# Optimization experiments

Hardware: AMD Instinct MI355X
Metric: run time of the kernel (lower is better)

The kernel has to match this reference:

```python
"""Hybrid decoder trunk: DEPTH layers of one pre-RMSNorm mixer sub-layer with two parallel
causal token-mixer branches (chunkwise multi-scale retention, differential attention with
ALiBi and QK-norm), each widened with a SiLU gate path, projected to D_MODEL, merged by
per-channel sigmoid gates computed from the normalised input, then one output projection.

Inputs:
  x               (BATCH, SEQ, D_MODEL)          residual stream
  norm_g          (DEPTH, D_MODEL)               pre-RMSNorm gains
  w_in            (DEPTH, D_MODEL, N_IN)         single combined input projection
  ret_norm_g      (DEPTH, RET_V)                 retention per-head output norm gains
  ret_w_o         (DEPTH, RET_V, D_MODEL)        retention branch -> D_MODEL
  diff_q_norm_g   (DEPTH, DIFF_DK)               QK-norm gain for queries
  diff_k_norm_g   (DEPTH, DIFF_DK)               QK-norm gain for keys
  diff_lq1/lk1/lq2/lk2 (DEPTH, DIFF_DK)          lambda re-parameterisation vectors
  diff_sub_norm_g (DEPTH, DIFF_V)                differential attention per-head output norm gains
  diff_w_o        (DEPTH, DIFF_V, D_MODEL)       diff-attention branch -> D_MODEL
  w_out           (DEPTH, D_MODEL, D_MODEL)      single output projection
Output: (BATCH, SEQ, D_MODEL)
"""
import math
import jax, jax.numpy as jnp
from jax import lax
import numpy as np

D_MODEL = 1024
BATCH = 4
SEQ = 4096
DEPTH = 2

RET_HEADS = 8
RET_DK = 64
RET_DV = 128
RET_CHUNK = 128
DIFF_HEADS = 8
DIFF_DK = 64
DIFF_DV = 2 * DIFF_DK
Q_BLOCK = 128
EPS = 1e-6

RET_QK = RET_HEADS * RET_DK
RET_V = RET_HEADS * RET_DV
DIFF_QK = DIFF_HEADS * 2 * DIFF_DK
DIFF_V = DIFF_HEADS * DIFF_DV
IN_SPLITS = (RET_QK, RET_QK, RET_V, RET_V, DIFF_QK, DIFF_QK, DIFF_V, DIFF_V, D_MODEL, D_MODEL)
N_IN = 2 * RET_QK + 2 * RET_V + 2 * DIFF_QK + 2 * DIFF_V + 2 * D_MODEL


def rms_norm(x, g):
    xf = x.astype(jnp.float32)
    xf = xf * lax.rsqrt(jnp.mean(xf * xf, axis=-1, keepdims=True) + EPS)
    return xf * g.astype(jnp.float32)


def retention(q, k, v):
    """Chunkwise-recurrent multi-scale retention. q,k: (B,S,H,dk), v: (B,S,H,dv)."""
    B, S, H, dk = q.shape
    dv = v.shape[-1]
    C = RET_CHUNK
    n = S // C
    log_gamma = jnp.log1p(-jnp.exp2(-5.0 - jnp.arange(H, dtype=jnp.float32)))
    pos = jnp.arange(C, dtype=jnp.float32)
    rel = pos[:, None] - pos[None, :]
    inner_decay = jnp.where(rel >= 0, jnp.exp(jnp.maximum(rel, 0.0)[None] * log_gamma[:, None, None]), 0.0)
    q_decay = jnp.exp((pos + 1.0)[None] * log_gamma[:, None])
    k_decay = jnp.exp((C - 1.0 - pos)[None] * log_gamma[:, None])
    chunk_decay = jnp.exp(C * log_gamma)

    def to_chunks(t):
        return t.astype(jnp.float32).reshape(B, n, C, H, t.shape[-1]).transpose(1, 0, 3, 2, 4)

    qc = to_chunks(q)
    kc = to_chunks(k) * (dk ** -0.5)
    vc = to_chunks(v)

    def step(state, inp):
        qi, ki, vi = inp
        scores = jnp.einsum('bhnd,bhmd->bhnm', qi, ki) * inner_decay
        out = (jnp.einsum('bhnm,bhme->bhne', scores, vi)
               + jnp.einsum('bhnd,bhde->bhne', qi, state) * q_decay[..., None])
        state = (state * chunk_decay[:, None, None]
                 + jnp.einsum('bhmd,bhme->bhde', ki * k_decay[..., None], vi))
        return state, out

    state0 = jnp.zeros((B, H, dk, dv), jnp.float32)
    _, out = lax.scan(step, state0, (qc, kc, vc))
    return out.transpose(1, 0, 3, 2, 4).reshape(B, S, H, dv)


def diff_attention(q, k, v, lam):
    """Causal differential attention with ALiBi. q,k: (B,S,H,2,dk), v: (B,S,H,dv)."""
    B, S, H, _, dk = q.shape
    slopes = jnp.exp2(-8.0 * jnp.arange(1, H + 1, dtype=jnp.float32) / H)
    q = q.astype(jnp.float32) * (dk ** -0.5)
    k = k.astype(jnp.float32)
    v = v.astype(jnp.float32)
    outs = []
    for i in range(S // Q_BLOCK):
        start, end = i * Q_BLOCK, (i + 1) * Q_BLOCK
        qb = q[:, start:end]
        kb = k[:, :end]
        vb = v[:, :end]
        dist = (jnp.arange(start, end)[:, None] - jnp.arange(end)[None, :]).astype(jnp.float32)
        s = jnp.einsum('bqhjd,bkhjd->bhjqk', qb, kb) - slopes[None, :, None, None, None] * dist
        s = jnp.where(dist >= 0, s, -jnp.inf)
        p = jax.nn.softmax(s, axis=-1)
        a = p[:, :, 0] - lam * p[:, :, 1]
        outs.append(jnp.einsum('bhqk,bkhe->bqhe', a, vb))
    return jnp.concatenate(outs, axis=1)


def setup_inputs(seed: int = 0) -> dict:
    key = jax.random.key(seed)
    ks = jax.random.split(key, 15)
    f32 = jnp.float32
    n = lambda k, s: jax.random.normal(k, s, f32)
    return {
        "x": n(ks[0], (BATCH, SEQ, D_MODEL)),
        "norm_g": 1.0 + 0.02 * n(ks[1], (DEPTH, D_MODEL)),
        "w_in": n(ks[2], (DEPTH, D_MODEL, N_IN)) * D_MODEL ** -0.5,
        "ret_norm_g": 1.0 + 0.02 * n(ks[3], (DEPTH, RET_V)),
        "ret_w_o": n(ks[4], (DEPTH, RET_V, D_MODEL)) * RET_V ** -0.5,
        "diff_q_norm_g": 1.0 + 0.02 * n(ks[5], (DEPTH, DIFF_DK)),
        "diff_k_norm_g": 1.0 + 0.02 * n(ks[6], (DEPTH, DIFF_DK)),
        "diff_lq1": 0.1 * n(ks[7], (DEPTH, DIFF_DK)),
        "diff_lk1": 0.1 * n(ks[8], (DEPTH, DIFF_DK)),
        "diff_lq2": 0.1 * n(ks[9], (DEPTH, DIFF_DK)),
        "diff_lk2": 0.1 * n(ks[10], (DEPTH, DIFF_DK)),
        "diff_sub_norm_g": 1.0 + 0.02 * n(ks[11], (DEPTH, DIFF_V)),
        "diff_w_o": n(ks[12], (DEPTH, DIFF_V, D_MODEL)) * DIFF_V ** -0.5,
        "w_out": n(ks[13], (DEPTH, D_MODEL, D_MODEL)) * D_MODEL ** -0.5,
    }


def reference(x, norm_g, w_in, ret_norm_g, ret_w_o, diff_q_norm_g, diff_k_norm_g,
              diff_lq1, diff_lk1, diff_lq2, diff_lk2, diff_sub_norm_g, diff_w_o, w_out):
    B, S, _ = x.shape
    split_idx = [int(v) for v in np.cumsum(IN_SPLITS)[:-1]]
    for l in range(DEPTH):
        h = rms_norm(x, norm_g[l]).astype(x.dtype)
        z = jnp.einsum('bsd,dn->bsn', h, w_in[l])
        (q_r, k_r, v_r, gate_r, q_d, k_d, v_d, gate_d,
         mg_r, mg_d) = jnp.split(z, split_idx, axis=-1)

        o_r = retention(q_r.reshape(B, S, RET_HEADS, RET_DK),
                        k_r.reshape(B, S, RET_HEADS, RET_DK),
                        v_r.reshape(B, S, RET_HEADS, RET_DV))
        o_r = rms_norm(o_r, ret_norm_g[l].reshape(RET_HEADS, RET_DV)).reshape(B, S, RET_V)
        o_r = (o_r * jax.nn.silu(gate_r.astype(jnp.float32))).astype(x.dtype)
        y_r = jnp.einsum('bse,ed->bsd', o_r, ret_w_o[l])

        lam_init = 0.8 - 0.6 * math.exp(-0.3 * l)
        lam = (jnp.exp(jnp.sum(diff_lq1[l].astype(jnp.float32) * diff_lk1[l].astype(jnp.float32)))
               - jnp.exp(jnp.sum(diff_lq2[l].astype(jnp.float32) * diff_lk2[l].astype(jnp.float32)))
               + lam_init)
        qd = rms_norm(q_d.reshape(B, S, DIFF_HEADS, 2, DIFF_DK), diff_q_norm_g[l])
        kd = rms_norm(k_d.reshape(B, S, DIFF_HEADS, 2, DIFF_DK), diff_k_norm_g[l])
        o_d = diff_attention(qd, kd, v_d.reshape(B, S, DIFF_HEADS, DIFF_DV), lam)
        o_d = rms_norm(o_d, diff_sub_norm_g[l].reshape(DIFF_HEADS, DIFF_DV)) * (1.0 - lam_init)
        o_d = (o_d.reshape(B, S, DIFF_V) * jax.nn.silu(gate_d.astype(jnp.float32))).astype(x.dtype)
        y_d = jnp.einsum('bse,ed->bsd', o_d, diff_w_o[l])

        m = jax.nn.sigmoid(mg_r) * y_r + jax.nn.sigmoid(mg_d) * y_d
        x = (x + jnp.einsum('bsd,de->bse', m, w_out[l])).astype(x.dtype)
    return x
```

## Files before the change

### kernel.hip

```cpp
#include <hip/hip_runtime.h>
#include <cstdio>
#include <cstdint>
#include <cstddef>

constexpr int DM = 1024, BATCH = 4, SEQ = 4096, DEPTH = 2, T = BATCH * SEQ, NIN = 9216;
constexpr float EPS = 1e-6f;
constexpr float LOG2E = 1.4426950408889634f;

typedef unsigned short bf16;
typedef short bf16x8 __attribute__((ext_vector_type(8)));
typedef float f32x4 __attribute__((ext_vector_type(4)));
typedef unsigned u32x4 __attribute__((ext_vector_type(4)));
#define LAS __attribute__((address_space(3)))
#define GAS __attribute__((address_space(1)))

__device__ __forceinline__ float bf2f(bf16 v) { return __uint_as_float(((unsigned)v) << 16); }
__device__ __forceinline__ unsigned f2bf_u(float f) { unsigned u = __float_as_uint(f); return (u + 0x7fffu + ((u >> 16) & 1u)) >> 16; }
__device__ __forceinline__ bf16 f2bf(float f) { return (bf16)f2bf_u(f); }
__device__ __forceinline__ unsigned pk2(float lo, float hi) { return f2bf_u(lo) | (f2bf_u(hi) << 16); }
typedef float f32x2_t __attribute__((ext_vector_type(2))); typedef __bf16 bf16x2_t __attribute__((ext_vector_type(2)));
__device__ __forceinline__ unsigned cvt_pk_bf16(float lo, float hi) { f32x2_t v = {lo, hi}; bf16x2_t b = __builtin_convertvector(v, bf16x2_t); return __builtin_bit_cast(unsigned, b); }
__device__ __forceinline__ float fast_sigmoid(float v) { return __builtin_amdgcn_rcpf(1.0f + __builtin_amdgcn_exp2f(-v * LOG2E)); }
__device__ __forceinline__ float lo_bf(unsigned w) { return __uint_as_float(w << 16); }
__device__ __forceinline__ float hi_bf(unsigned w) { return __uint_as_float(w & 0xffff0000u); }
// ... 291 lines not shown
    __device__ __forceinline__ bool next(int i, pg8::Unit& u) const {
        if (i >= 1) return false;
        int pm, pn; pg8::tile_of(c, 64, 4, pm, pn); u.pm = pm; u.pn = pn; u.kind = K_OUT; u.a = Mb + (size_t)pm * TSTEP; u.b = Wout + (size_t)pn * TSTEP; return true;
    }
};


namespace att {
typedef float f32x16 __attribute__((ext_vector_type(16)));
typedef short s16x4 __attribute__((ext_vector_type(4)));
typedef short v4i16_t __attribute__((ext_vector_type(4)));
constexpr int SLOT_OFF = 65536, SLOT_BYTES = 32768, V_OFF = 16384;
__device__ __forceinline__ int crow(int r, int hi) { return (r & 3) + 8 * (r >> 2) + 4 * hi; }
__device__ __forceinline__ s16x4 vtr(LAS const unsigned char* p) { return __builtin_bit_cast(s16x4, __builtin_amdgcn_ds_read_tr16_b64_v4i16((LAS v4i16_t*)p)); }
#define ATT_MFMA(a, b, c) __builtin_amdgcn_mfma_f32_32x32x16_bf16(a, b, c, 0, 0, 0)

__device__ __forceinline__ void attn_unit(LAS unsigned char* lds, const unsigned char* ws, const int b, const int h, const int qb, const float lam, const float omli, const float* __restrict__ gsub, const int win) {
    int tid_ = threadIdx.x; asm volatile("" : "+v"(tid_));
    const int tid = tid_, lane = tid & 63, r32 = lane & 31, hi = lane >> 5, w = __builtin_amdgcn_readfirstlane(tid >> 6), rg = w & 3, kg = w >> 2;
    const bf16* QD = (const bf16*)(ws + WS_QD); const bf16* KD = (const bf16*)(ws + WS_KD); const bf16* VD = (const bf16*)(ws + WS_VD); bf16* SGD = (bf16*)(ws + WS_SGD);
    const size_t tb = (size_t)b * SEQ; const int q0 = qb * 128, NT = (q0 + 128) / 64;
    const int T0 = (q0 > win ? q0 - win : 0) >> 6;
#pragma unroll
    for (int k = 0; k < 4; ++k) { const int p = 4 * kg + k; const bf16* src = QD + (tb + q0 + 32 * rg + r32) * 1024 + h * 128 + (p >> 2) * 64 + (p & 3) * 16 + hi * 8;
        __builtin_amdgcn_global_load_lds((const unsigned*)src, (LAS unsigned*)(lds + rg * 8192 + p * 1024), 16, 0, 0); }
    const bf16* ksrc = KD + (tb + lane) * 1024 + h * 128 + (w & 7) * 8;
    const bf16* vsrc = VD + (tb + 16 * (w & 3) + (lane >> 2)) * 1024 + h * 128 + (w >> 2) * 32 + (lane & 3) * 8;
#define ATT_STAGE(t, slot) do { _Pragma("unroll") for (int rr = 0; rr < 2; ++rr) { \
        __builtin_amdgcn_global_load_lds((const unsigned*)(ksrc + (size_t)(t) * 65536 + rr * 64), (LAS unsigned*)(lds + SLOT_OFF + (slot) * SLOT_BYTES + (rr * 8 + w) * 1024), 16, 0, 0); \
        __builtin_amdgcn_global_load_lds((const unsigned*)(vsrc + (size_t)(t) * 65536 + rr * 64), (LAS unsigned*)(lds + SLOT_OFF + (slot) * SLOT_BYTES + V_OFF + (rr * 8 + w) * 1024), 16, 0, 0); } } while (0)
    ATT_STAGE(T0, 0);
    __syncthreads();
    const float slope = __builtin_amdgcn_exp2f(-(float)(h + 1)) * LOG2E;
    const int n = q0 + 32 * rg + r32;
    f32x16 O[2][4];
#pragma unroll
    for (int j = 0; j < 2; ++j)
#pragma unroll
        for (int e = 0; e < 4; ++e)
#pragma unroll
            for (int r = 0; r < 16; ++r) O[j][e][r] = 0.f;
    float lsum[2] = {0.f, 0.f};
    const int qoff = rg * 8192 + lane * 16;
    const int koff = hi * 1024 + (32 * kg + r32) * 16;
    const int voff = V_OFF + 2 * kg * 1024 + ((lane >> 4) & 1) * 32 + (lane & 3) * 8 + (4 * hi + ((lane & 15) >> 2)) * 64;
    for (int t = T0; t < NT; ++t) {
        if (t + 1 < NT) ATT_STAGE(t + 1, (t + 1 - T0) & 1);
        const int k0 = t * 64 + 32 * kg;
        if (k0 <= q0 + 32 * rg + 31) {
            LAS const unsigned char* slot = lds + SLOT_OFF + ((t - T0) & 1) * SLOT_BYTES;
            float sl = slope; asm volatile("" : "+v"(sl));
            const int dn = n - k0 - 4 * hi; const float base = -sl * (float)dn;
            const bool diag = (k0 + 31 > q0 + 32 * rg);
#pragma unroll
            for (int j = 0; j < 2; ++j) {
                f32x16 p0;
#pragma unroll
                for (int r = 0; r < 16; ++r) { const int kc = (r & 3) + 8 * (r >> 2); p0[r] = __builtin_fmaf(sl, (float)kc, base); }
                if (diag) {
#pragma unroll
                    for (int r = 0; r < 16; ++r) { const int kc = (r & 3) + 8 * (r >> 2); if (kc > dn) p0[r] = -INFINITY; }
                }
#pragma unroll
                for (int d0 = 0; d0 < 4; ++d0) {
                    const bf16x8 kf0 = *(LAS const bf16x8*)(slot + koff + (j * 8 + 2 * d0) * 1024);
                    const bf16x8 qf = *(LAS const bf16x8*)(lds + qoff + (j * 4 + d0) * 1024);
                    p0 = ATT_MFMA(kf0, qf, p0);
                }
                float s = 0.f;
#pragma unroll
                for (int r = 0; r < 16; ++r) { p0[r] = __builtin_amdgcn_exp2f(p0[r]); s += p0[r]; }
                lsum[j] += s;
                u32x4 pw[2];
#pragma unroll
                for (int i = 0; i < 4; ++i) { pw[0][i] = cvt_pk_bf16(p0[2 * i], p0[2 * i + 1]); pw[1][i] = cvt_pk_bf16(p0[8 + 2 * i], p0[9 + 2 * i]); }
#pragma unroll
                for (int eb = 0; eb < 4; ++eb)
#pragma unroll
                    for (int ks = 0; ks < 2; ++ks) {
                        const s16x4 vlo = vtr(slot + voff + eb * 4096 + ks * 1024), vhi = vtr(slot + voff + eb * 4096 + ks * 1024 + 512);
                        const bf16x8 vf = (bf16x8){vlo[0], vlo[1], vlo[2], vlo[3], vhi[0], vhi[1], vhi[2], vhi[3]};
                        O[j][eb] = ATT_MFMA(__builtin_bit_cast(bf16x8, pw[ks]), vf, O[j][eb]);
                    }
            }
        }
        __syncthreads();
    }
    lsum[0] += __shfl_xor(lsum[0], 32); lsum[1] += __shfl_xor(lsum[1], 32);
    LAS float* dump = (LAS float*)(lds + rg * 32768);
    LAS float* lx = (LAS float*)(lds + 131072 + rg * 1024);
    if (kg == 1) {
#pragma unroll
        for (int j = 0; j < 2; ++j)
#pragma unroll
            for (int eb = 0; eb < 4; ++eb)
#pragma unroll
                for (int r = 0; r < 16; ++r) dump[((j * 4 + eb) * 16 + r) * 64 + lane] = O[j][eb][r];
        lx[lane] = lsum[0]; lx[64 + lane] = lsum[1];
    }
    asm volatile("s_waitcnt lgkmcnt(0)" ::: "memory");
    __syncthreads();
    if (kg == 0) {
#pragma unroll
        for (int j = 0; j < 2; ++j)
#pragma unroll
            for (int eb = 0; eb < 4; ++eb)
                {
#pragma unroll
                  for (int r = 0; r < 16; ++r) O[j][eb][r] += dump[((j * 4 + eb) * 16 + r) * 64 + lane];
                  asm volatile("s_waitcnt lgkmcnt(0)" : "+v"(O[j][eb]) :: "memory"); }
        lsum[0] += lx[lane]; lsum[1] += lx[64 + lane];
        asm volatile("s_waitcnt lgkmcnt(0)" ::: "memory");
        int r32e = r32; asm volatile("" : "+v"(r32e));
        LAS float* wsf = lx + 128;
        if (hi == 0) { wsf[r32] = 1.0f / lsum[0]; wsf[32 + r32] = lam / lsum[1]; }
        asm volatile("s_waitcnt lgkmcnt(0)" ::: "memory");
        float gv[4];
#pragma unroll
        for (int eb = 0; eb < 4; ++eb) gv[eb] = gsub[h * 128 + eb * 32 + r32e] * omli;
#pragma unroll
        for (int half = 0; half < 2; ++half) {
            bf16 gt[8][4];
#pragma unroll
            for (int r8 = 0; r8 < 8; ++r8) { const bf16* rowp = SGD + (tb + q0 + 32 * rg + crow(half * 8 + r8, hi)) * 1024 + h * 128 + r32e;
#pragma unroll
                for (int eb = 0; eb < 4; ++eb) gt[r8][eb] = rowp[eb * 32]; }
#pragma unroll
            for (int r8 = 0; r8 < 8; ++r8) { const int r = half * 8 + r8; const int qr = crow(r, hi); const float i0 = wsf[qr], i1 = wsf[32 + qr];
                float o[4], ss = 0.f;
#pragma unroll
                for (int eb = 0; eb < 4; ++eb) { o[eb] = O[0][eb][r] * i0 - O[1][eb][r] * i1; ss += o[eb] * o[eb]; }
                ss += __shfl_xor(ss, 1); ss += __shfl_xor(ss, 2); ss += __shfl_xor(ss, 4); ss += __shfl_xor(ss, 8); ss += __shfl_xor(ss, 16);
                const float rs = __builtin_amdgcn_rsqf(ss * (1.0f / 128.0f) + EPS);
                bf16* rowp = SGD + (tb + q0 + 32 * rg + qr) * 1024 + h * 128 + r32e;
#pragma unroll
                for (int eb = 0; eb < 4; ++eb) rowp[eb * 32] = f2bf(o[eb] * rs * gv[eb] * bf2f(gt[r8][eb]));
            }
            asm volatile("" ::: "memory");
        }
    }
    asm volatile("s_waitcnt lgkmcnt(0)" ::: "memory");
    __syncthreads();
#undef ATT_STAGE
}
}

namespace ret {
using att::f32x16; using att::s16x4; using att::crow; using att::vtr;
constexpr int SET = 49152, KT = 0, VI = 16384, OST = 98304, ST = 131072, RED = 147456;
__device__ __forceinline__ void ret_unit(LAS unsigned char* lds, const unsigned char* ws, const int b, const int h, const float* __restrict__ gn) {
    int tid_ = threadIdx.x; asm volatile("" : "+v"(tid_));
    const int tid = tid_, lane = tid & 63, r32 = lane & 31, hi = lane >> 5, w = __builtin_amdgcn_readfirstlane(tid >> 6);
    const int ib = w & 3, eh = w >> 2, dh = w & 1, ebo = w >> 1;
    const bf16* QR = (const bf16*)(ws + WS_QR); const bf16* KR = (const bf16*)(ws + WS_KR); const bf16* VR = (const bf16*)(ws + WS_VR); bf16* SGR = (bf16*)(ws + WS_SGR);
    const size_t tb = (size_t)b * SEQ;
    const float lg = __log2f(1.0f - __builtin_amdgcn_exp2f(-5.0f - (float)h)), gC = __builtin_amdgcn_exp2f(128.0f * lg);
    for (int i = tid; i < 16384 / 16; i += 512) *(LAS u32x4*)(lds + ST + i * 16) = (u32x4){0u, 0u, 0u, 0u};
    f32x16 sblk;
#pragma unroll
    for (int r = 0; r < 16; ++r) sblk[r] = 0.f;
    const int vpat = ((lane >> 4) & 1) * 32 + (lane & 3) * 8 + (4 * hi + ((lane & 15) >> 2)) * 64;
    const int prow = tid >> 4, pcol = (tid & 15) * 8;
    f32x4 gA = *(const f32x4*)(gn + h * 128 + pcol), gB = *(const f32x4*)(gn + h * 128 + pcol + 4);
#define RET_STAGE(c, s) do { const size_t t0_ = tb + (size_t)(c) * 128; LAS unsigned char* sb_ = lds + (s) * SET; \
        _Pragma("unroll") for (int k = 0; k < 2; ++k) { const int p = 2 * w + k, d2 = p >> 3, kg = p & 7; \
            __builtin_amdgcn_global_load_lds((const unsigned*)(KR + (t0_ + 16 * kg + (lane >> 2)) * 512 + h * 64 + d2 * 32 + (lane & 3) * 8), (LAS unsigned*)(sb_ + KT + p * 1024), 16, 0, 0); } \
        _Pragma("unroll") for (int k = 0; k < 4; ++k) { const int p = 4 * w + k, eg = p >> 3, kg = p & 7; \
            __builtin_amdgcn_global_load_lds((const unsigned*)(VR + (t0_ + 16 * kg + (lane >> 2)) * 1024 + h * 128 + eg * 32 + (lane & 3) * 8), (LAS unsigned*)(sb_ + VI + p * 1024), 16, 0, 0); } } while (0)
    RET_STAGE(0, 0);
    bf16x8 qn[4];
#pragma unroll
    for (int d0 = 0; d0 < 4; ++d0) qn[d0] = *(const bf16x8*)(QR + (tb + 32 * ib + r32) * 512 + h * 64 + d0 * 16 + hi * 8);
    for (int c = 0; c < SEQ / 128; ++c) {
        const size_t t0 = tb + (size_t)c * 128;
        __syncthreads();
        LAS const unsigned char* sb = lds + (c & 1) * SET;
        u32x4 gt[4];
#pragma unroll
        for (int k = 0; k < 4; ++k) gt[k] = *(const u32x4*)(SGR + (t0 + prow + 32 * k) * 1024 + h * 128 + pcol);
        bf16x8 qf[4];
#pragma unroll
        for (int d0 = 0; d0 < 4; ++d0) qf[d0] = qn[d0];
        if (c + 1 < SEQ / 128) { RET_STAGE(c + 1, (c + 1) & 1);
#pragma unroll
            for (int d0 = 0; d0 < 4; ++d0) qn[d0] = *(const bf16x8*)(QR + (t0 + 128 + 32 * ib + r32) * 512 + h * 64 + d0 * 16 + hi * 8); }
        f32x16 O[2];
#pragma unroll
        for (int eb = 0; eb < 2; ++eb)
#pragma unroll
            for (int r = 0; r < 16; ++r) O[eb][r] = 0.f;
#pragma unroll
        for (int jb = 0; jb < 4; ++jb) {
            if (jb <= ib) {
                f32x16 s;
#pragma unroll
                for (int r = 0; r < 16; ++r) s[r] = 0.f;
#pragma unroll
                for (int d0 = 0; d0 < 4; ++d0) { const bf16x8 kf = *(LAS const bf16x8*)(sb + KT + (d0 >> 1) * 8192 + (32 * jb + r32) * 64 + ((d0 & 1) * 16 + 8 * hi) * 2); s = ATT_MFMA(kf, qf[d0], s); }
                if (jb == ib) {
#pragma unroll
                    for (int r = 0; r < 16; ++r) if (crow(r, hi) > r32) s[r] = 0.f;
                }
                u32x4 pw[2];
#pragma unroll
                for (int i = 0; i < 4; ++i) { pw[0][i] = cvt_pk_bf16(s[2 * i], s[2 * i + 1]); pw[1][i] = cvt_pk_bf16(s[8 + 2 * i], s[9 + 2 * i]); }
#pragma unroll
                for (int eb = 0; eb < 2; ++eb)
#pragma unroll
                    for (int ks = 0; ks < 2; ++ks) { LAS const unsigned char* vp = sb + VI + (2 * eh + eb) * 8192 + (2 * jb + ks) * 1024 + vpat;
                        const s16x4 vlo = vtr(vp), vhi = vtr(vp + 512);
                        O[eb] = ATT_MFMA(__builtin_bit_cast(bf16x8, pw[ks]), ((bf16x8){vlo[0], vlo[1], vlo[2], vlo[3], vhi[0], vhi[1], vhi[2], vhi[3]}), O[eb]); }
            }
        }
#pragma unroll
        for (int eb = 0; eb < 2; ++eb)
#pragma unroll
            for (int d0 = 0; d0 < 4; ++d0) { const bf16x8 sf = *(LAS const bf16x8*)(lds + ST + (32 * (2 * eh + eb) + r32) * 128 + (16 * d0 + 8 * hi) * 2); O[eb] = ATT_MFMA(qf[d0], sf, O[eb]); }
        { f32x16 kv;
#pragma unroll
          for (int r = 0; r < 16; ++r) kv[r] = 0.f;
#pragma unroll
          for (int ks = 0; ks < 8; ++ks) { LAS const unsigned char* kp = sb + KT + dh * 8192 + ks * 1024 + vpat; LAS const unsigned char* vp = sb + VI + ebo * 8192 + ks * 1024 + vpat;
              const s16x4 klo = vtr(kp), khi = vtr(kp + 512), vlo = vtr(vp), vhi = vtr(vp + 512);
              kv = ATT_MFMA(((bf16x8){klo[0], klo[1], klo[2], klo[3], khi[0], khi[1], khi[2], khi[3]}), ((bf16x8){vlo[0], vlo[1], vlo[2], vlo[3], vhi[0], vhi[1], vhi[2], vhi[3]}), kv); }
#pragma unroll
          for (int r = 0; r < 16; ++r) sblk[r] = gC * (sblk[r] + kv[r]); }
        float ss[16];
#pragma unroll
        for (int r = 0; r < 16; ++r) { float s2 = O[0][r] * O[0][r] + O[1][r] * O[1][r];
            s2 += __shfl_xor(s2, 1); s2 += __shfl_xor(s2, 2); s2 += __shfl_xor(s2, 4); s2 += __shfl_xor(s2, 8); s2 += __shfl_xor(s2, 16); ss[r] = s2; }
        if (r32 == 0) {
#pragma unroll
            for (int r = 0; r < 16; ++r) ((LAS float*)(lds + RED))[(32 * ib + crow(r, hi)) * 2 + eh] = ss[r]; }
#pragma unroll
        for (int r = 0; r < 16; ++r) { LAS bf16* sp = (LAS bf16*)(lds + OST) + (32 * ib + crow(r, hi)) * 128 + 64 * eh + r32; sp[0] = f2bf(O[0][r]); sp[32] = f2bf(O[1][r]); }
        asm volatile("s_waitcnt lgkmcnt(0)" ::: "memory"); __builtin_amdgcn_s_barrier(); asm volatile("" ::: "memory");
#pragma unroll
        for (int g = 0; g < 4; ++g) { unsigned long long v = (unsigned long long)cvt_pk_bf16(sblk[4 * g], sblk[4 * g + 1]) | ((unsigned long long)cvt_pk_bf16(sblk[4 * g + 2], sblk[4 * g + 3]) << 32);
            *(LAS unsigned long long*)(lds + ST + (32 * ebo + r32) * 128 + (32 * dh + 8 * g + 4 * hi) * 2) = v; }
#pragma unroll
        for (int k = 0; k < 4; ++k) { const int row = prow + 32 * k; const LAS float* rp = (const LAS float*)(lds + RED) + row * 2;
            const float rs = __builtin_amdgcn_rsqf((rp[0] + rp[1]) * (1.0f / 128.0f) + EPS);
            const u32x4 ov = *(LAS const u32x4*)(lds + OST + row * 256 + pcol * 2); const u32x4 gg = gt[k];
            u32x4 res;
            res.x = cvt_pk_bf16(lo_bf(ov.x) * rs * gA[0] * lo_bf(gg.x), hi_bf(ov.x) * rs * gA[1] * hi_bf(gg.x));
            res.y = cvt_pk_bf16(lo_bf(ov.y) * rs * gA[2] * lo_bf(gg.y), hi_bf(ov.y) * rs * gA[3] * hi_bf(gg.y));
            res.z = cvt_pk_bf16(lo_bf(ov.z) * rs * gB[0] * lo_bf(gg.z), hi_bf(ov.z) * rs * gB[1] * hi_bf(gg.z));
            res.w = cvt_pk_bf16(lo_bf(ov.w) * rs * gB[2] * lo_bf(gg.w), hi_bf(ov.w) * rs * gB[3] * hi_bf(gg.w));
            *(u32x4*)(SGR + (t0 + row) * 1024 + h * 128 + pcol) = res; }
    }
    __syncthreads();
#undef RET_STAGE
}
}

__device__ const unsigned short att_order[1024] = {223, 255, 479, 511, 735, 767, 991, 1023, 222, 254, 478, 510, 734, 766, 990, 1022, 221, 253, 477, 509, 733, 765, 989, 1021, 220, 252, 476, 508, 732, 764, 988, 1020, 219, 251, 475, 507, 731, 763, 987, 1019, 218, 250, 474, 506, 730, 762, 986, 1018, 217, 249, 473, 505, 729, 761, 985, 1017, 216, 248, 472, 504, 728, 760, 984, 1016, 215, 247, 471, 503, 727, 759, 983, 1015, 214, 246, 470, 502, 726, 758, 982, 1014, 213, 245, 469, 501, 725, 757, 981, 1013, 212, 244, 468, 500, 724, 756, 980, 1012, 179, 180, 181, 182, 183, 184, 185, 186, 187, 188, 189, 190, 191, 211, 243, 435, 436, 437, 438, 439, 440, 441, 442, 443, 444, 445, 446, 447, 467, 499, 691, 692, 693, 694, 695, 696, 697, 698, 699, 700, 701, 702, 703, 723, 755, 947, 948, 949, 950, 951, 952, 953, 954, 955, 956, 957, 958, 959, 979, 1011, 178, 210, 242, 434, 466, 498, 690, 722, 754, 946, 978, 1010, 177, 209, 241, 433, 465, 497, 689, 721, 753, 945, 977, 1009, 176, 208, 240, 432, 464, 496, 688, 720, 752, 944, 976, 1008, 175, 207, 239, 431, 463, 495, 687, 719, 751, 943, 975, 1007, 174, 206, 238, 430, 462, 494, 686, 718, 750, 942, 974, 1006, 173, 205, 237, 429, 461, 493, 685, 717, 749, 941, 973, 1005, 172, 204, 236, 428, 460, 492, 684, 716, 748, 940, 972, 1004, 171, 203, 235, 427, 459, 491, 683, 715, 747, 939, 971, 1003, 170, 202, 234, 426, 458, 490, 682, 714, 746, 938, 970, 1002, 138, 139, 140, 141, 142, 143, 144, 145, 146, 147, 148, 149, 150, 151, 152, 153, 154, 155, 156, 157, 158, 159, 394, 395, 396, 397, 398, 399, 400, 401, 402, 403, 404, 405, 406, 407, 408, 409, 410, 411, 412, 413, 414, 415, 650, 651, 652, 653, 654, 655, 656, 657, 658, 659, 660, 661, 662, 663, 664, 665, 666, 667, 668, 669, 670, 671, 906, 907, 908, 909, 910, 911, 912, 913, 914, 915, 916, 917, 918, 919, 920, 921, 922, 923, 924, 925, 926, 927, 137, 169, 201, 233, 393, 425, 457, 489, 649, 681, 713, 745, 905, 937, 969, 1001, 136, 168, 200, 232, 392, 424, 456, 488, 648, 680, 712, 744, 904, 936, 968, 1000, 135, 167, 199, 231, 391, 423, 455, 487, 647, 679, 711, 743, 903, 935, 967, 999, 134, 166, 198, 230, 390, 422, 454, 486, 646, 678, 710, 742, 902, 934, 966, 998, 101, 102, 103, 104, 105, 106, 107, 108, 109, 110, 111, 112, 113, 114, 115, 116, 117, 118, 119, 120, 121, 122, 123, 124, 125, 126, 127, 133, 165, 197, 229, 357, 358, 359, 360, 361, 362, 363, 364, 365, 366, 367, 368, 369, 370, 371, 372, 373, 374, 375, 376, 377, 378, 379, 380, 381, 382, 383, 389, 421, 453, 485, 613, 614, 615, 616, 617, 618, 619, 620, 621, 622, 623, 624, 625, 626, 627, 628, 629, 630, 631, 632, 633, 634, 635, 636, 637, 638, 639, 645, 677, 709, 741, 869, 870, 871, 872, 873, 874, 875, 876, 877, 878, 879, 880, 881, 882, 883, 884, 885, 886, 887, 888, 889, 890, 891, 892, 893, 894, 895, 901, 933, 965, 997, 100, 132, 164, 196, 228, 356, 388, 420, 452, 484, 612, 644, 676, 708, 740, 868, 900, 932, 964, 996, 99, 131, 163, 195, 227, 355, 387, 419, 451, 483, 611, 643, 675, 707, 739, 867, 899, 931, 963, 995, 67, 68, 69, 70, 71, 72, 73, 74, 75, 76, 77, 78, 79, 80, 81, 82, 83, 84, 85, 86, 87, 88, 89, 90, 91, 92, 93, 94, 95, 323, 324, 325, 326, 327, 328, 329, 330, 331, 332, 333, 334, 335, 336, 337, 338, 339, 340, 341, 342, 343, 344, 345, 346, 347, 348, 349, 350, 351, 579, 580, 581, 582, 583, 584, 585, 586, 587, 588, 589, 590, 591, 592, 593, 594, 595, 596, 597, 598, 599, 600, 601, 602, 603, 604, 605, 606, 607, 835, 836, 837, 838, 839, 840, 841, 842, 843, 844, 845, 846, 847, 848, 849, 850, 851, 852, 853, 854, 855, 856, 857, 858, 859, 860, 861, 862, 863, 66, 98, 130, 162, 194, 226, 322, 354, 386, 418, 450, 482, 578, 610, 642, 674, 706, 738, 834, 866, 898, 930, 962, 994, 34, 35, 36, 37, 38, 39, 40, 41, 42, 43, 44, 45, 46, 47, 48, 49, 50, 51, 52, 53, 54, 55, 56, 57, 58, 59, 60, 61, 62, 63, 290, 291, 292, 293, 294, 295, 296, 297, 298, 299, 300, 301, 302, 303, 304, 305, 306, 307, 308, 309, 310, 311, 312, 313, 314, 315, 316, 317, 318, 319, 546, 547, 548, 549, 550, 551, 552, 553, 554, 555, 556, 557, 558, 559, 560, 561, 562, 563, 564, 565, 566, 567, 568, 569, 570, 571, 572, 573, 574, 575, 802, 803, 804, 805, 806, 807, 808, 809, 810, 811, 812, 813, 814, 815, 816, 817, 818, 819, 820, 821, 822, 823, 824, 825, 826, 827, 828, 829, 830, 831, 1, 2, 3, 4, 5, 6, 7, 8, 9, 10, 11, 12, 13, 14, 15, 16, 17, 18, 19, 20, 21, 22, 23, 24, 25, 26, 27, 28, 29, 30, 31, 33, 65, 97, 129, 161, 193, 225, 257, 258, 259, 260, 261, 262, 263, 264, 265, 266, 267, 268, 269, 270, 271, 272, 273, 274, 275, 276, 277, 278, 279, 280, 281, 282, 283, 284, 285, 286, 287, 289, 321, 353, 385, 417, 449, 481, 513, 514, 515, 516, 517, 518, 519, 520, 521, 522, 523, 524, 525, 526, 527, 528, 529, 530, 531, 532, 533, 534, 535, 536, 537, 538, 539, 540, 541, 542, 543, 545, 577, 609, 641, 673, 705, 737, 769, 770, 771, 772, 773, 774, 775, 776, 777, 778, 779, 780, 781, 782, 783, 784, 785, 786, 787, 788, 789, 790, 791, 792, 793, 794, 795, 796, 797, 798, 799, 801, 833, 865, 897, 929, 961, 993, 0, 32, 64, 96, 128, 160, 192, 224, 256, 288, 320, 352, 384, 416, 448, 480, 512, 544, 576, 608, 640, 672, 704, 736, 768, 800, 832, 864, 896, 928, 960, 992};
constexpr int CW_QUEUE = 2048;

#define XB_TMO      128
#define XB_XCNT(j)  (256  + 64 * (j))
#define XB_XSUB(j)  (1280 + 64 * (j))
#define XB_XGEN(j)  (2304 + 64 * (j))
#define XB_TOP      3328
#define XB_TOPGEN   3392
#define XCD_BAR_WORDS 3456
#define XB_SPIN_CAP (1u << 18)
__device__ __forceinline__ unsigned xb_ld(unsigned* p)              { return __hip_atomic_load(p, __ATOMIC_RELAXED, __HIP_MEMORY_SCOPE_AGENT); }
__device__ __forceinline__ unsigned xb_add(unsigned* p, unsigned v) { return __hip_atomic_fetch_add(p, v, __ATOMIC_RELAXED, __HIP_MEMORY_SCOPE_AGENT); }
__device__ __forceinline__ unsigned xb_xcc_id() { return (unsigned)__builtin_amdgcn_s_getreg((3 << 11) | 20) & 0xFu; }
#define XB_SPIN(cond, bar) do { unsigned _sp = 0; while (cond) { __builtin_amdgcn_s_sleep(1); \
    if ((++_sp & 255u) == 0u) { if (xb_ld(&(bar)[XB_TMO])) break; if (_sp > XB_SPIN_CAP) { atomicAdd(&(bar)[XB_TMO], 1u); break; } } } } while (0)
struct XcdBarrier { unsigned* bar; unsigned x; volatile LAS unsigned* st; };
__device__ __forceinline__ XcdBarrier xcd_barrier_post(unsigned* bar, volatile LAS unsigned* st) {
    XcdBarrier b; b.bar = bar; b.x = xb_xcc_id(); b.st = st;
    if (threadIdx.x == 0) (void)xb_add(&bar[XB_XCNT(b.x)], 1u);
    return b;
}
__device__ __forceinline__ void xcd_barrier_complete(unsigned* bar, unsigned x, unsigned& nloc, unsigned& nx) {
    const unsigned G = gridDim.x * gridDim.y * gridDim.z;
    unsigned sum, cnt, mine, sp = 0u;
    for (;;) {
        sum = 0u; cnt = 0u; mine = 0u;
#pragma unroll
        for (unsigned j = 0; j < 16; ++j) { const unsigned c = xb_ld(&bar[XB_XCNT(j)]); sum += c; cnt += (c > 0u) ? 1u : 0u; mine = (j == x) ? c : mine; }
        if (sum == G) break;
        __builtin_amdgcn_s_sleep(1);
        if ((++sp & 255u) == 0u) { if (xb_ld(&bar[XB_TMO])) break; if (sp > XB_SPIN_CAP) { atomicAdd(&bar[XB_TMO], 1u); break; } }
    }
// ... 81 lines not shown
    for (int u = tid; u < (LDS_BYTES - LDSCTL_OFF) / 4; u += NWAVES * 64) ((LAS unsigned*)(lds + LDSCTL_OFF))[u] = 0u;
    __syncthreads();
    const int lo = args.ph_lo, hi = args.ph_hi;
    XcdBarrier bar; bar.bar = ctl + CW_BAR + args.li * XCD_BAR_WORDS; bar.x = 0; bar.st = nullptr;
    if (hi - lo > 1) bar = xcd_barrier_post(ctl + CW_BAR + args.li * XCD_BAR_WORDS, MISC + 8);
#define IN(k) (lo <= (k) && (k) < hi)
#define SEAM(k) do { if (IN(k) && IN((k) + 1)) xcd_barrier(bar); } while (0)

    if (IN(0)) {
        unsigned char* const ws = ws_k; int lane = lane_k; asm volatile("" : "+v"(lane));
        bf16* Wt_in = (bf16*)(ws + WS_WIN); bf16* H = (bf16*)(ws + WS_H);
        LAS float* scr = (LAS float*)(lds + wave * 16384);
        const int gw = vcu * NWAVES + wave, NGW = G * NWAVES;
        constexpr int I_IN = (DM / 64) * (NIN / 32), I_SQ = (DM / 64) * (DM / 32);
        for (int it = gw; it < I_IN + 6 * I_SQ; it += NGW) {
            int r = it;
            if (r < I_IN) { p0_transpose_item(in_ptr(2), DM, NIN, Wt_in, scr, r, lane); continue; } r -= I_IN;
            const int which = r / I_SQ, item = r % I_SQ, l = which / 3, w = which % 3;
            const float* src = (w == 0 ? in_ptr(4) : w == 1 ? in_ptr(12) : in_ptr(13)) + (size_t)l * DM * DM;
            bf16* dst = (bf16*)(ws + (l == 0 ? WS_WRO : WS_W1) + (size_t)w * 2 * MiB);
            p0_transpose_item(src, DM, DM, dst, scr, item, lane);
        }
        const float* x0 = in_ptr(0); const float* g0 = in_ptr(1);
        for (int m = gw; m < T; m += NGW) rms_row_to_bf16(x0 + (size_t)m * DM, g0, H + (size_t)m * DM, lane);
        LDS_WAIT(); __syncthreads();
    }
    SEAM(0);

#pragma unroll 1
    for (int l = 0; l < DEPTH; ++l) {
        const int pb = 1 + 5 * l;
        if (IN(pb)) {
            unsigned char* const ws = ws_k;
            Epi<0> E; E.ws = ws; E.xin = nullptr; E.xout = nullptr; E.gq = in_ptr(5) + l * 64; E.gk = in_ptr(6) + l * 64;
            SchedG1A S{(const char*)(ws + WS_H), (const char*)(ws + WS_WIN), G, bx};
            pg8::gemm_phase<Epi<0>, SchedG1A, true, true>(lds, DM, S, E);
        }
        SEAM(pb);
        if (IN(pb + 1)) {
            unsigned char* const ws = ws_k;
            float s1 = 0.f, s2 = 0.f; { const float* q1 = in_ptr(7) + l * 64; const float* k1 = in_ptr(8) + l * 64; const float* q2 = in_ptr(9) + l * 64; const float* k2 = in_ptr(10) + l * 64;
                for (int i = 0; i < 64; ++i) { s1 += q1[i] * k1[i]; s2 += q2[i] * k2[i]; } }
            const float lam_init = 0.8f - 0.6f * __expf(-0.3f * (float)l), lam = __expf(s1) - __expf(s2) + lam_init;
            const float* gsub = in_ptr(11) + l * 1024;
            float gqm = 0.f, gkm = 0.f; { const float* gq = in_ptr(5) + l * 64; const float* gk = in_ptr(6) + l * 64; for (int i = 0; i < 64; ++i) { gqm = fmaxf(gqm, fabsf(gq[i])); gkm = fmaxf(gkm, fabsf(gk[i])); } }
            const float Bnd = 1.02f * 8.0f * LOG2E * gqm * gkm;
            const float* gret = in_ptr(3) + l * 1024;
            unsigned* qhead = ctl + CW_QUEUE + 64 * l;
            for (;;) {
                if (tid == 0) MISC[16] = __hip_atomic_fetch_add(qhead, 1u, __ATOMIC_RELAXED, __HIP_MEMORY_SCOPE_AGENT);
                __syncthreads();
                const int item = (int)MISC[16];
                __syncthreads();
                if (item >= 32 + 1024) break;
                if (item < 32) ret::ret_unit(lds, ws, item >> 3, item & 7, gret);
                else { const int u = att_order[item - 32], bh = u >> 5, hh = bh & 7;
                    const float wf = (2.0f * Bnd + 28.0f) / (__builtin_amdgcn_exp2f(-(float)(hh + 1)) * LOG2E);
                    att::attn_unit(lds, ws, bh >> 3, hh, u & 31, lam, 1.0f - lam_init, gsub, wf < 8192.f ? (int)wf + 1 : 8192); }
            }
        }
        SEAM(pb + 1);
        if (IN(pb + 2)) {
            unsigned char* const ws = ws_k;
            Epi<1> E; E.ws = ws; E.xin = nullptr; E.xout = nullptr; E.gq = nullptr; E.gk = nullptr;
            SchedP34 S{(const char*)ws, (const char*)(ws + (l == 0 ? WS_WRO : WS_W1)), bx};
            pg8::gemm_phase<Epi<1>, SchedP34, true, true>(lds, DM, S, E);
        }
        SEAM(pb + 2);
        if (IN(pb + 3)) {
            unsigned char* const ws = ws_k;
            Epi<2> E; E.ws = ws; E.xin = (l == 0) ? in_ptr(0) : (const float*)in_ptr(14); E.xout = (float*)in_ptr(14); E.gq = nullptr; E.gk = nullptr;
            SchedG4 S{(const char*)(ws + WS_MBF), (const char*)(ws + (l == 0 ? WS_WRO : WS_W1) + 4 * MiB), bx};
            pg8::gemm_phase<Epi<2>, SchedG4, false, true>(lds, DM, S, E);
        }
        SEAM(pb + 3);
        if (l == 0) {
            if (IN(5)) {
                unsigned char* const ws = ws_k; int lane = lane_k; asm volatile("" : "+v"(lane));
                bf16* Wt_in = (bf16*)(ws + WS_WIN); bf16* H = (bf16*)(ws + WS_H);
                LAS float* scr = (LAS float*)(lds + wave * 16384);
                const int gw = vcu * NWAVES + wave, NGW = G * NWAVES;
                constexpr int I_IN = (DM / 64) * (NIN / 32);
                const float* w1 = in_ptr(2) + (size_t)DM * NIN;
                for (int it = gw; it < I_IN; it += NGW) p0_transpose_item(w1, DM, NIN, Wt_in, scr, it, lane);
                const float* x1 = in_ptr(14); const float* g1 = in_ptr(1) + DM;
                for (int m = gw; m < T; m += NGW) rms_row_to_bf16(x1 + (size_t)m * DM, g1, H + (size_t)m * DM, lane);
                LDS_WAIT(); __syncthreads();
            }
            SEAM(5);
        }
    }
#undef IN
#undef SEAM
}

__global__ void __launch_bounds__(128) k_ret_naive(const bf16* __restrict__ QR, const bf16* __restrict__ KR, const bf16* __restrict__ VR, bf16* SGR, const float* __restrict__ gn) {
    __shared__ float qs[16][64];
    __shared__ float ks[32][65];
    __shared__ float vs[32][128];
    __shared__ float ps[16][32];
    __shared__ float rsv[16];
    const int tid = threadIdx.x, qb = blockIdx.x & 255, bh = blockIdx.x >> 8, h = bh & 7, b = bh >> 3;
    const int n0 = qb * 16; const size_t tb = (size_t)b * SEQ;
    const float lg2 = log2f(1.0f - exp2f(-5.0f - (float)h));
    for (int i = tid; i < 16 * 64; i += 128) qs[i >> 6][i & 63] = bf2f(QR[(tb + n0 + (i >> 6)) * 512 + h * 64 + (i & 63)]);
    float acc[16];
#pragma unroll
    for (int r = 0; r < 16; ++r) acc[r] = 0.f;
    for (int k0 = 0; k0 < n0 + 16; k0 += 32) {
// ... 96 lines not shown
```

Baseline: 1.447 ms.

## Split retention into sequence quarters, swap MFMA operands for row-contiguous epilogues

Each retention (batch, head) work item is split into four sequence quarters, giving 128 queue items instead of 32. Each item first rebuilds the carried state by running the KV-accumulation recurrence over all preceding chunks, then processes its own eight chunks. This gives the work queue finer-grained, better-balanced items at the cost of redundant state recomputation. The attention and retention MFMAs also swap operands so each lane holds a contiguous row segment. That lets the RMS-norm reduction use one cross-half shuffle instead of a butterfly, and the gated writes become 64-bit vector stores rather than scattered scalar bf16 stores. The two differential-attention score halves are also interleaved so their MFMAs can overlap.

```diff
diff --git a/kernel.hip b/kernel.hip
--- a/kernel.hip
+++ b/kernel.hip
@@ -367,37 +367,46 @@
             float sl = slope; asm volatile("" : "+v"(sl));
             const int dn = n - k0 - 4 * hi; const float base = -sl * (float)dn;
             const bool diag = (k0 + 31 > q0 + 32 * rg);
-#pragma unroll
-            for (int j = 0; j < 2; ++j) {
-                f32x16 p0;
-#pragma unroll
-                for (int r = 0; r < 16; ++r) { const int kc = (r & 3) + 8 * (r >> 2); p0[r] = __builtin_fmaf(sl, (float)kc, base); }
-                if (diag) {
-#pragma unroll
-                    for (int r = 0; r < 16; ++r) { const int kc = (r & 3) + 8 * (r >> 2); if (kc > dn) p0[r] = -INFINITY; }
+            f32x16 pA, pB;
+#pragma unroll
+            for (int r = 0; r < 16; ++r) { const int kc = (r & 3) + 8 * (r >> 2); pA[r] = __builtin_fmaf(sl, (float)kc, base); }
+            if (diag) {
+#pragma unroll
+                for (int r = 0; r < 16; ++r) { const int kc = (r & 3) + 8 * (r >> 2); if (kc > dn) pA[r] = -INFINITY; }
+            }
+            pB = pA;
+#pragma unroll
+            for (int d0 = 0; d0 < 4; ++d0) {
+                const bf16x8 kfa = *(LAS const bf16x8*)(slot + koff + (2 * d0) * 1024), kfb = *(LAS const bf16x8*)(slot + koff + (8 + 2 * d0) * 1024);
+                const bf16x8 qfa = *(LAS const bf16x8*)(lds + qoff + d0 * 1024), qfb = *(LAS const bf16x8*)(lds + qoff + (4 + d0) * 1024);
+                pA = ATT_MFMA(kfa, qfa, pA); pB = ATT_MFMA(kfb, qfb, pB);
+            }
+            bf16x8 vf[4][2];
+#pragma unroll
+            for (int eb = 0; eb < 4; ++eb)
+#pragma unroll
+                for (int ks = 0; ks < 2; ++ks) { const s16x4 vlo = vtr(slot + voff + eb * 4096 + ks * 1024), vhi = vtr(slot + voff + eb * 4096 + ks * 1024 + 512);
+                    vf[eb][ks] = (bf16x8){vlo[0], vlo[1], vlo[2], vlo[3], vhi[0], vhi[1], vhi[2], vhi[3]}; }
+            u32x4 pwA[2], pwB[2];
+            { float s = 0.f;
+#pragma unroll
+              for (int r = 0; r < 16; ++r) { pA[r] = __builtin_amdgcn_exp2f(pA[r]); s += pA[r]; }
+              lsum[0] += s;
+#pragma unroll
+              for (int i = 0; i < 4; ++i) { pwA[0][i] = cvt_pk_bf16(pA[2 * i], pA[2 * i + 1]); pwA[1][i] = cvt_pk_bf16(pA[8 + 2 * i], pA[9 + 2 * i]); } }
+            { float s = 0.f;
+#pragma unroll
+              for (int r = 0; r < 16; ++r) { pB[r] = __builtin_amdgcn_exp2f(pB[r]); s += pB[r]; }
+              lsum[1] += s;
+#pragma unroll
+              for (int i = 0; i < 4; ++i) { pwB[0][i] = cvt_pk_bf16(pB[2 * i], pB[2 * i + 1]); pwB[1][i] = cvt_pk_bf16(pB[8 + 2 * i], pB[9 + 2 * i]); } }
+#pragma unroll
+            for (int eb = 0; eb < 4; ++eb)
+#pragma unroll
+                for (int ks = 0; ks < 2; ++ks) {
+                    O[0][eb] = ATT_MFMA(vf[eb][ks], __builtin_bit_cast(bf16x8, pwA[ks]), O[0][eb]);
+                    O[1][eb] = ATT_MFMA(vf[eb][ks], __builtin_bit_cast(bf16x8, pwB[ks]), O[1][eb]);
                 }
-#pragma unroll
-                for (int d0 = 0; d0 < 4; ++d0) {
-                    const bf16x8 kf0 = *(LAS const bf16x8*)(slot + koff + (j * 8 + 2 * d0) * 1024);
-                    const bf16x8 qf = *(LAS const bf16x8*)(lds + qoff + (j * 4 + d0) * 1024);
-                    p0 = ATT_MFMA(kf0, qf, p0);
-                }
-                float s = 0.f;
-#pragma unroll
-                for (int r = 0; r < 16; ++r) { p0[r] = __builtin_amdgcn_exp2f(p0[r]); s += p0[r]; }
-                lsum[j] += s;
-                u32x4 pw[2];
-#pragma unroll
-                for (int i = 0; i < 4; ++i) { pw[0][i] = cvt_pk_bf16(p0[2 * i], p0[2 * i + 1]); pw[1][i] = cvt_pk_bf16(p0[8 + 2 * i], p0[9 + 2 * i]); }
-#pragma unroll
-                for (int eb = 0; eb < 4; ++eb)
-#pragma unroll
-                    for (int ks = 0; ks < 2; ++ks) {
-                        const s16x4 vlo = vtr(slot + voff + eb * 4096 + ks * 1024), vhi = vtr(slot + voff + eb * 4096 + ks * 1024 + 512);
-                        const bf16x8 vf = (bf16x8){vlo[0], vlo[1], vlo[2], vlo[3], vhi[0], vhi[1], vhi[2], vhi[3]};
-                        O[j][eb] = ATT_MFMA(__builtin_bit_cast(bf16x8, pw[ks]), vf, O[j][eb]);
-                    }
-            }
         }
         __syncthreads();
     }
@@ -427,30 +436,26 @@
         lsum[0] += lx[lane]; lsum[1] += lx[64 + lane];
         asm volatile("s_waitcnt lgkmcnt(0)" ::: "memory");
         int r32e = r32; asm volatile("" : "+v"(r32e));
-        LAS float* wsf = lx + 128;
-        if (hi == 0) { wsf[r32] = 1.0f / lsum[0]; wsf[32 + r32] = lam / lsum[1]; }
-        asm volatile("s_waitcnt lgkmcnt(0)" ::: "memory");
-        float gv[4];
-#pragma unroll
-        for (int eb = 0; eb < 4; ++eb) gv[eb] = gsub[h * 128 + eb * 32 + r32e] * omli;
-#pragma unroll
-        for (int half = 0; half < 2; ++half) {
-            bf16 gt[8][4];
-#pragma unroll
-            for (int r8 = 0; r8 < 8; ++r8) { const bf16* rowp = SGD + (tb + q0 + 32 * rg + crow(half * 8 + r8, hi)) * 1024 + h * 128 + r32e;
-#pragma unroll
-                for (int eb = 0; eb < 4; ++eb) gt[r8][eb] = rowp[eb * 32]; }
-#pragma unroll
-            for (int r8 = 0; r8 < 8; ++r8) { const int r = half * 8 + r8; const int qr = crow(r, hi); const float i0 = wsf[qr], i1 = wsf[32 + qr];
-                float o[4], ss = 0.f;
-#pragma unroll
-                for (int eb = 0; eb < 4; ++eb) { o[eb] = O[0][eb][r] * i0 - O[1][eb][r] * i1; ss += o[eb] * o[eb]; }
-                ss += __shfl_xor(ss, 1); ss += __shfl_xor(ss, 2); ss += __shfl_xor(ss, 4); ss += __shfl_xor(ss, 8); ss += __shfl_xor(ss, 16);
-                const float rs = __builtin_amdgcn_rsqf(ss * (1.0f / 128.0f) + EPS);
-                bf16* rowp = SGD + (tb + q0 + 32 * rg + qr) * 1024 + h * 128 + r32e;
-#pragma unroll
-                for (int eb = 0; eb < 4; ++eb) rowp[eb * 32] = f2bf(o[eb] * rs * gv[eb] * bf2f(gt[r8][eb]));
-            }
+        const float i0 = 1.0f / lsum[0], i1 = lam / lsum[1];
+        float ss = 0.f;
+#pragma unroll
+        for (int eb = 0; eb < 4; ++eb)
+#pragma unroll
+            for (int r = 0; r < 16; ++r) { const float o = O[0][eb][r] * i0 - O[1][eb][r] * i1; O[0][eb][r] = o; ss += o * o; }
+        ss += __shfl_xor(ss, 32);
+        const float rs = __builtin_amdgcn_rsqf(ss * (1.0f / 128.0f) + EPS) * omli;
+        bf16* rowp = SGD + (tb + q0 + 32 * rg + r32e) * 1024 + h * 128 + 4 * hi;
+        const float* gp = gsub + h * 128 + 4 * hi;
+#pragma unroll
+        for (int eb = 0; eb < 4; ++eb) {
+            unsigned long long gt[4];
+#pragma unroll
+            for (int g = 0; g < 4; ++g) gt[g] = *(const unsigned long long*)(rowp + 32 * eb + 8 * g);
+#pragma unroll
+            for (int g = 0; g < 4; ++g) { const f32x4 gg = *(const f32x4*)(gp + 32 * eb + 8 * g); const unsigned glo = (unsigned)gt[g], ghi = (unsigned)(gt[g] >> 32);
+                const unsigned w0 = cvt_pk_bf16(O[0][eb][4 * g] * rs * gg[0] * lo_bf(glo), O[0][eb][4 * g + 1] * rs * gg[1] * hi_bf(glo));
+                const unsigned w1 = cvt_pk_bf16(O[0][eb][4 * g + 2] * rs * gg[2] * lo_bf(ghi), O[0][eb][4 * g + 3] * rs * gg[3] * hi_bf(ghi));
+                *(unsigned long long*)(rowp + 32 * eb + 8 * g) = (unsigned long long)w0 | ((unsigned long long)w1 << 32); }
             asm volatile("" ::: "memory");
         }
     }
@@ -463,7 +468,7 @@
 namespace ret {
 using att::f32x16; using att::s16x4; using att::crow; using att::vtr;
 constexpr int SET = 49152, KT = 0, VI = 16384, OST = 98304, ST = 131072, RED = 147456;
-__device__ __forceinline__ void ret_unit(LAS unsigned char* lds, const unsigned char* ws, const int b, const int h, const float* __restrict__ gn) {
+__device__ __forceinline__ void ret_unit(LAS unsigned char* lds, const unsigned char* ws, const int b, const int h, const float* __restrict__ gn, const int c0, const int c1) {
     int tid_ = threadIdx.x; asm volatile("" : "+v"(tid_));
     const int tid = tid_, lane = tid & 63, r32 = lane & 31, hi = lane >> 5, w = __builtin_amdgcn_readfirstlane(tid >> 6);
     const int ib = w & 3, eh = w >> 2, dh = w & 1, ebo = w >> 1;
@@ -482,11 +487,32 @@
             __builtin_amdgcn_global_load_lds((const unsigned*)(KR + (t0_ + 16 * kg + (lane >> 2)) * 512 + h * 64 + d2 * 32 + (lane & 3) * 8), (LAS unsigned*)(sb_ + KT + p * 1024), 16, 0, 0); } \
         _Pragma("unroll") for (int k = 0; k < 4; ++k) { const int p = 4 * w + k, eg = p >> 3, kg = p & 7; \
             __builtin_amdgcn_global_load_lds((const unsigned*)(VR + (t0_ + 16 * kg + (lane >> 2)) * 1024 + h * 128 + eg * 32 + (lane & 3) * 8), (LAS unsigned*)(sb_ + VI + p * 1024), 16, 0, 0); } } while (0)
-    RET_STAGE(0, 0);
+    if (c0 > 0) {
+        RET_STAGE(0, 0);
+        for (int c = 0; c < c0; ++c) {
+            __syncthreads();
+            if (c + 1 < c0) RET_STAGE(c + 1, (c + 1) & 1);
+            LAS const unsigned char* sb = lds + (c & 1) * SET;
+            f32x16 kv;
+#pragma unroll
+            for (int r = 0; r < 16; ++r) kv[r] = 0.f;
+#pragma unroll
+            for (int ks = 0; ks < 8; ++ks) { LAS const unsigned char* kp = sb + KT + dh * 8192 + ks * 1024 + vpat; LAS const unsigned char* vp = sb + VI + ebo * 8192 + ks * 1024 + vpat;
+                const s16x4 klo = vtr(kp), khi = vtr(kp + 512), vlo = vtr(vp), vhi = vtr(vp + 512);
+                kv = ATT_MFMA(((bf16x8){klo[0], klo[1], klo[2], klo[3], khi[0], khi[1], khi[2], khi[3]}), ((bf16x8){vlo[0], vlo[1], vlo[2], vlo[3], vhi[0], vhi[1], vhi[2], vhi[3]}), kv); }
+#pragma unroll
+            for (int r = 0; r < 16; ++r) sblk[r] = gC * (sblk[r] + kv[r]);
+        }
+        __syncthreads();
+#pragma unroll
+        for (int g = 0; g < 4; ++g) { unsigned long long v = (unsigned long long)cvt_pk_bf16(sblk[4 * g], sblk[4 * g + 1]) | ((unsigned long long)cvt_pk_bf16(sblk[4 * g + 2], sblk[4 * g + 3]) << 32);
+            *(LAS unsigned long long*)(lds + ST + (32 * ebo + r32) * 128 + (32 * dh + 8 * g + 4 * hi) * 2) = v; }
+    }
+    RET_STAGE(c0, c0 & 1);
     bf16x8 qn[4];
 #pragma unroll
-    for (int d0 = 0; d0 < 4; ++d0) qn[d0] = *(const bf16x8*)(QR + (tb + 32 * ib + r32) * 512 + h * 64 + d0 * 16 + hi * 8);
-    for (int c = 0; c < SEQ / 128; ++c) {
+    for (int d0 = 0; d0 < 4; ++d0) qn[d0] = *(const bf16x8*)(QR + (tb + (size_t)c0 * 128 + 32 * ib + r32) * 512 + h * 64 + d0 * 16 + hi * 8);
+    for (int c = c0; c < c1; ++c) {
         const size_t t0 = tb + (size_t)c * 128;
         __syncthreads();
         LAS const unsigned char* sb = lds + (c & 1) * SET;
@@ -496,7 +522,7 @@
         bf16x8 qf[4];
 #pragma unroll
         for (int d0 = 0; d0 < 4; ++d0) qf[d0] = qn[d0];
-        if (c + 1 < SEQ / 128) { RET_STAGE(c + 1, (c + 1) & 1);
+        if (c + 1 < c1) { RET_STAGE(c + 1, (c + 1) & 1);
 #pragma unroll
             for (int d0 = 0; d0 < 4; ++d0) qn[d0] = *(const bf16x8*)(QR + (t0 + 128 + 32 * ib + r32) * 512 + h * 64 + d0 * 16 + hi * 8); }
         f32x16 O[2];
@@ -524,13 +550,13 @@
 #pragma unroll
                     for (int ks = 0; ks < 2; ++ks) { LAS const unsigned char* vp = sb + VI + (2 * eh + eb) * 8192 + (2 * jb + ks) * 1024 + vpat;
                         const s16x4 vlo = vtr(vp), vhi = vtr(vp + 512);
-                        O[eb] = ATT_MFMA(__builtin_bit_cast(bf16x8, pw[ks]), ((bf16x8){vlo[0], vlo[1], vlo[2], vlo[3], vhi[0], vhi[1], vhi[2], vhi[3]}), O[eb]); }
+                        O[eb] = ATT_MFMA(((bf16x8){vlo[0], vlo[1], vlo[2], vlo[3], vhi[0], vhi[1], vhi[2], vhi[3]}), __builtin_bit_cast(bf16x8, pw[ks]), O[eb]); }
             }
         }
 #pragma unroll
         for (int eb = 0; eb < 2; ++eb)
 #pragma unroll
-            for (int d0 = 0; d0 < 4; ++d0) { const bf16x8 sf = *(LAS const bf16x8*)(lds + ST + (32 * (2 * eh + eb) + r32) * 128 + (16 * d0 + 8 * hi) * 2); O[eb] = ATT_MFMA(qf[d0], sf, O[eb]); }
+            for (int d0 = 0; d0 < 4; ++d0) { const bf16x8 sf = *(LAS const bf16x8*)(lds + ST + (32 * (2 * eh + eb) + r32) * 128 + (16 * d0 + 8 * hi) * 2); O[eb] = ATT_MFMA(sf, qf[d0], O[eb]); }
         { f32x16 kv;
 #pragma unroll
           for (int r = 0; r < 16; ++r) kv[r] = 0.f;
@@ -540,15 +566,18 @@
               kv = ATT_MFMA(((bf16x8){klo[0], klo[1], klo[2], klo[3], khi[0], khi[1], khi[2], khi[3]}), ((bf16x8){vlo[0], vlo[1], vlo[2], vlo[3], vhi[0], vhi[1], vhi[2], vhi[3]}), kv); }
 #pragma unroll
           for (int r = 0; r < 16; ++r) sblk[r] = gC * (sblk[r] + kv[r]); }
-        float ss[16];
-#pragma unroll
-        for (int r = 0; r < 16; ++r) { float s2 = O[0][r] * O[0][r] + O[1][r] * O[1][r];
-            s2 += __shfl_xor(s2, 1); s2 += __shfl_xor(s2, 2); s2 += __shfl_xor(s2, 4); s2 += __shfl_xor(s2, 8); s2 += __shfl_xor(s2, 16); ss[r] = s2; }
-        if (r32 == 0) {
-#pragma unroll
-            for (int r = 0; r < 16; ++r) ((LAS float*)(lds + RED))[(32 * ib + crow(r, hi)) * 2 + eh] = ss[r]; }
-#pragma unroll
-        for (int r = 0; r < 16; ++r) { LAS bf16* sp = (LAS bf16*)(lds + OST) + (32 * ib + crow(r, hi)) * 128 + 64 * eh + r32; sp[0] = f2bf(O[0][r]); sp[32] = f2bf(O[1][r]); }
+        { float s2 = 0.f;
+#pragma unroll
+          for (int eb = 0; eb < 2; ++eb)
+#pragma unroll
+              for (int r = 0; r < 16; ++r) s2 += O[eb][r] * O[eb][r];
+          s2 += __shfl_xor(s2, 32);
+          if (hi == 0) ((LAS float*)(lds + RED))[(32 * ib + r32) * 2 + eh] = s2; }
+#pragma unroll
+        for (int eb = 0; eb < 2; ++eb)
+#pragma unroll
+            for (int g = 0; g < 4; ++g) *(LAS unsigned long long*)(lds + OST + (32 * ib + r32) * 256 + (64 * eh + 32 * eb + 8 * g + 4 * hi) * 2) =
+                (unsigned long long)cvt_pk_bf16(O[eb][4 * g], O[eb][4 * g + 1]) | ((unsigned long long)cvt_pk_bf16(O[eb][4 * g + 2], O[eb][4 * g + 3]) << 32);
         asm volatile("s_waitcnt lgkmcnt(0)" ::: "memory"); __builtin_amdgcn_s_barrier(); asm volatile("" ::: "memory");
 #pragma unroll
         for (int g = 0; g < 4; ++g) { unsigned long long v = (unsigned long long)cvt_pk_bf16(sblk[4 * g], sblk[4 * g + 1]) | ((unsigned long long)cvt_pk_bf16(sblk[4 * g + 2], sblk[4 * g + 3]) << 32);
@@ -736,9 +765,9 @@
                 __syncthreads();
                 const int item = (int)MISC[16];
                 __syncthreads();
-                if (item >= 32 + 1024) break;
-                if (item < 32) ret::ret_unit(lds, ws, item >> 3, item & 7, gret);
-                else { const int u = att_order[item - 32], bh = u >> 5, hh = bh & 7;
+                if (item >= 128 + 1024) break;
+                if (item < 128) { const int qt = 3 - (item >> 5), bh2 = item & 31; ret::ret_unit(lds, ws, bh2 >> 3, bh2 & 7, gret, 8 * qt, 8 * qt + 8); }
+                else { const int u = att_order[item - 128], bh = u >> 5, hh = bh & 7;
                     const float wf = (2.0f * Bnd + 28.0f) / (__builtin_amdgcn_exp2f(-(float)(hh + 1)) * LOG2E);
                     att::attn_unit(lds, ws, bh >> 3, hh, u & 31, lam, 1.0f - lam_init, gsub, wf < 8192.f ? (int)wf + 1 : 8192); }
             }
```

Result: faster. 1.303 ms (-10.0%).
